# Kernel tuning notes

Hardware: AMD Instinct MI355X
Metric: run time of the kernel (lower is better)

The kernel has to match this reference:

```python
"""Two-layer interleaved hybrid decoder trunk (causal).

Layer 0 uses token mixer A (causal multi-scale pooling, PoolFormer style),
layer 1 uses token mixer B (MoBA block-sparse attention with learned block
choice, QK-norm and rotary). Every layer is a single pre-RMSNorm sub-layer whose
input projection also yields a SiLU gate path (Mamba-block style widening) that
multiplies the mixer output before the output projection.

Inputs:  x (BATCH, SEQ, D_MODEL) float32 plus per-layer weights.
Output:  (BATCH, SEQ, D_MODEL) float32 residual stream after DEPTH layers.
"""
import jax, jax.numpy as jnp
from jax import lax

D_MODEL = 1024
BATCH = 2
SEQ = 8192
DEPTH = 2

EXPAND = 2
D_INNER = EXPAND * D_MODEL
POOL_WINDOWS = (2, 4, 8, 16)
N_POOL_GROUPS = len(POOL_WINDOWS)
POOL_GROUP_DIM = D_INNER // N_POOL_GROUPS
HEAD_DIM = 128
N_HEADS = D_INNER // HEAD_DIM
MOBA_BLOCK = 256
MOBA_TOPK = 3
Q_CHUNK = 16
ROPE_THETA = 10000.0
EPS = 1e-6


def rms_norm(x, g):
    xf = x.astype(jnp.float32)
    y = xf * lax.rsqrt(jnp.mean(xf * xf, axis=-1, keepdims=True) + EPS)
    return (y * g.astype(jnp.float32)).astype(x.dtype)


def rope(x):
    S = x.shape[2]
    inv = ROPE_THETA ** (-jnp.arange(0, HEAD_DIM, 2, dtype=jnp.float32) / HEAD_DIM)
    ang = jnp.arange(S, dtype=jnp.float32)[:, None] * inv[None, :]
    cos, sin = jnp.cos(ang), jnp.sin(ang)
    xf = x.astype(jnp.float32)
    x1, x2 = xf[..., : HEAD_DIM // 2], xf[..., HEAD_DIM // 2:]
    out = jnp.concatenate([x1 * cos - x2 * sin, x2 * cos + x1 * sin], axis=-1)
    return out.astype(x.dtype)


def pool_mixer(u, w_pool, pool_scale):
    B, S, _ = u.shape
    uf = u.astype(jnp.float32).reshape(B, S, N_POOL_GROUPS, POOL_GROUP_DIM)
    cs = jnp.cumsum(uf, axis=1)
    pos = jnp.arange(1, S + 1, dtype=jnp.float32)
    outs = []
    for g, w in enumerate(POOL_WINDOWS):
        cg = cs[:, :, g]
        lag = jnp.pad(cg, ((0, 0), (w, 0), (0, 0)))[:, :S]
        cnt = jnp.minimum(pos, float(w))[None, :, None]
        outs.append((cg - lag) / cnt - uf[:, :, g])
    pooled = jnp.stack(outs, axis=2).astype(u.dtype)
    mixed = jnp.einsum('bsgc,gcd->bsgd', pooled, w_pool).reshape(B, S, D_INNER)
    return mixed * pool_scale


def pool_layer(x, norm_g, w_in, w_pool, pool_scale, w_out):
    h = rms_norm(x, norm_g)
    u, z = jnp.split(h @ w_in, 2, axis=-1)
    y = pool_mixer(u, w_pool, pool_scale) * jax.nn.silu(z)
    return x + y @ w_out


def moba_attention(q, k, v):
    B, H, S, dh = q.shape
    nb = -(-S // MOBA_BLOCK)
    pad = nb * MOBA_BLOCK - S
    kp = jnp.pad(k, ((0, 0), (0, 0), (0, pad), (0, 0)))
    vp = jnp.pad(v, ((0, 0), (0, 0), (0, pad), (0, 0)))
    kb = kp.reshape(B, H, nb, MOBA_BLOCK, dh)
    vb = vp.reshape(B, H, nb, MOBA_BLOCK, dh)
    k_mean = jnp.mean(kb.astype(jnp.float32), axis=3)

    q_blk = jnp.arange(S) // MOBA_BLOCK
    gate = jnp.einsum('bhsd,bhnd->bhsn', q.astype(jnp.float32), k_mean)
    past = jnp.arange(nb)[None, :] < q_blk[:, None]
    gate = jnp.where(past, gate, -jnp.inf)
    n_sel = min(MOBA_TOPK, nb)
    _, sel = lax.top_k(gate, n_sel)
    sel_valid = sel < q_blk[:, None]

    nc = S // Q_CHUNK

    def to_chunks(t):
        return jnp.moveaxis(t.reshape(B, H, nc, Q_CHUNK, *t.shape[3:]), 2, 0)

    scale = HEAD_DIM ** -0.5
    gather = jax.vmap(jax.vmap(lambda blocks, idx: blocks[idx]))

    def chunk_fn(args):
        c, qc, selc, validc = args
        start = c * Q_CHUNK
        own = start // MOBA_BLOCK
        k_own = lax.dynamic_slice_in_dim(kp, own * MOBA_BLOCK, MOBA_BLOCK, axis=2)
        v_own = lax.dynamic_slice_in_dim(vp, own * MOBA_BLOCK, MOBA_BLOCK, axis=2)
        q_pos = start + jnp.arange(Q_CHUNK)
        k_pos = own * MOBA_BLOCK + jnp.arange(MOBA_BLOCK)
        s_own = jnp.einsum('bhqd,bhkd->bhqk', qc, k_own).astype(jnp.float32) * scale
        s_own = jnp.where(k_pos[None, :] <= q_pos[:, None], s_own, -jnp.inf)
        k_sel = gather(kb, selc)
        v_sel = gather(vb, selc)
        s_sel = jnp.einsum('bhqd,bhqnkd->bhqnk', qc, k_sel).astype(jnp.float32) * scale
        s_sel = jnp.where(validc[..., None], s_sel, -jnp.inf)
        s = jnp.concatenate([s_own, s_sel.reshape(B, H, Q_CHUNK, n_sel * MOBA_BLOCK)], axis=-1)
        p = jax.nn.softmax(s, axis=-1).astype(v.dtype)
        p_own = p[..., :MOBA_BLOCK]
        p_sel = p[..., MOBA_BLOCK:].reshape(B, H, Q_CHUNK, n_sel, MOBA_BLOCK)
        return (jnp.einsum('bhqk,bhkd->bhqd', p_own, v_own)
                + jnp.einsum('bhqnk,bhqnkd->bhqd', p_sel, v_sel))

    out = lax.map(chunk_fn, (jnp.arange(nc), to_chunks(q), to_chunks(sel), to_chunks(sel_valid)))
    return jnp.moveaxis(out, 0, 2).reshape(B, H, S, dh)


def moba_layer(x, norm_g, w_in, q_norm, k_norm, w_out):
    B, S, _ = x.shape
    h = rms_norm(x, norm_g)
    q, k, v, z = jnp.split(h @ w_in, 4, axis=-1)

    def heads(t):
        return t.reshape(B, S, N_HEADS, HEAD_DIM).transpose(0, 2, 1, 3)

    q = rope(rms_norm(heads(q), q_norm))
    k = rope(rms_norm(heads(k), k_norm))
    v = heads(v)
    o = moba_attention(q, k, v).transpose(0, 2, 1, 3).reshape(B, S, D_INNER)
    return x + (o * jax.nn.silu(z)) @ w_out


def setup_inputs(seed: int = 0) -> dict:
    key = jax.random.key(seed)
    ks = jax.random.split(key, 12)
    f32 = jnp.float32
    nrm = jax.random.normal
    x = nrm(ks[0], (BATCH, SEQ, D_MODEL), f32)
    norm0 = 1.0 + 0.02 * nrm(ks[1], (D_MODEL,), f32)
    w_in0 = nrm(ks[2], (D_MODEL, 2 * D_INNER), f32) * D_MODEL ** -0.5
    w_pool0 = nrm(ks[3], (N_POOL_GROUPS, POOL_GROUP_DIM, POOL_GROUP_DIM), f32) * POOL_GROUP_DIM ** -0.5
    pool_scale0 = 1.0 + 0.02 * nrm(ks[4], (D_INNER,), f32)
    w_out0 = nrm(ks[5], (D_INNER, D_MODEL), f32) * D_INNER ** -0.5
    norm1 = 1.0 + 0.02 * nrm(ks[6], (D_MODEL,), f32)
    w_in1 = nrm(ks[7], (D_MODEL, 4 * D_INNER), f32) * D_MODEL ** -0.5
    q_norm1 = 1.0 + 0.02 * nrm(ks[8], (HEAD_DIM,), f32)
    k_norm1 = 1.0 + 0.02 * nrm(ks[9], (HEAD_DIM,), f32)
    w_out1 = nrm(ks[10], (D_INNER, D_MODEL), f32) * D_INNER ** -0.5
    return {"x": x,
            "norm0": norm0, "w_in0": w_in0, "w_pool0": w_pool0,
            "pool_scale0": pool_scale0, "w_out0": w_out0,
            "norm1": norm1, "w_in1": w_in1, "q_norm1": q_norm1,
            "k_norm1": k_norm1, "w_out1": w_out1}


def reference(x, norm0, w_in0, w_pool0, pool_scale0, w_out0,
              norm1, w_in1, q_norm1, k_norm1, w_out1):
    layers = (
        (pool_layer, (norm0, w_in0, w_pool0, pool_scale0, w_out0)),
        (moba_layer, (norm1, w_in1, q_norm1, k_norm1, w_out1)),
    )
    for i in range(DEPTH):
        layer_fn, params = layers[i]
        x = layer_fn(x, *params)
    return x
```

## Files before the change

kernel.hip:

```cpp
#include <hip/hip_runtime.h>
#include <hip/hip_cooperative_groups.h>
#include <cstdio>
#include <cstdint>
namespace cg = cooperative_groups;

#define LAS __attribute__((address_space(3)))
typedef unsigned short bf16_t;
typedef short bf16x8 __attribute__((ext_vector_type(8)));
typedef float f32x4 __attribute__((ext_vector_type(4)));
typedef float f32x2 __attribute__((ext_vector_type(2)));
typedef unsigned u32x4 __attribute__((ext_vector_type(4)));
typedef unsigned u32x2 __attribute__((ext_vector_type(2)));

constexpr int SEQ = 8192, NBATCH = 2, M = NBATCH * SEQ, D = 1024, DI = 2048, NH = 16, HD = 128, BLK = 256, NB = SEQ / BLK;
constexpr int NG = 4, HG = NH / NG, GW = HG * HD;
constexpr float EPS = 1e-6f;
constexpr float QSCALE = 0.08838834764831845f * 1.4426950408889634f;

constexpr size_t MiB = 1u << 20;
constexpr size_t WS_CTL = 0, CTL_BYTES = 65536;
constexpr size_t WS_BAR = 8192;
constexpr size_t WS_KMEAN = 1 * MiB;
constexpr size_t WS_SEL = 2 * MiB;
constexpr size_t WS_LPART = 3 * MiB;
// ... 181 lines not shown
    }
};
template <int lda, int ldb> struct MapPlain { __device__ __forceinline__ size_t a_off(const Unit& u) const { return (size_t)u.pm * BM * lda; } __device__ __forceinline__ size_t b_off(const Unit& u) const { return (size_t)u.pn * BM * ldb; } };
struct MapPool { __device__ __forceinline__ size_t a_off(const Unit& u) const { return (size_t)u.pm * BM * DI + (size_t)(u.pn >> 1) * 512; } __device__ __forceinline__ size_t b_off(const Unit& u) const { return (size_t)u.pn * BM * 512; } };
struct MapQkvz { int g; __device__ __forceinline__ size_t a_off(const Unit& u) const { return (size_t)u.pm * BM * D; } __device__ __forceinline__ size_t b_off(const Unit& u) const { return (size_t)((u.pn >> 1) * DI + g * GW + (u.pn & 1) * BM) * D; } };
}

#define XB_TMO      128
#define XB_XCNT(j)  (256  + 64 * (j))
#define XB_XSUB(j)  (1280 + 64 * (j))
#define XB_XGEN(j)  (2304 + 64 * (j))
#define XB_TOP      3328
#define XB_TOPGEN   3392
#define XCD_BAR_WORDS 3456
#define XB_SPIN_CAP (1u << 18)
__device__ __forceinline__ unsigned xb_ld(unsigned* p)              { return __hip_atomic_load(p, __ATOMIC_RELAXED, __HIP_MEMORY_SCOPE_AGENT); }
__device__ __forceinline__ unsigned xb_add(unsigned* p, unsigned v) { return __hip_atomic_fetch_add(p, v, __ATOMIC_RELAXED, __HIP_MEMORY_SCOPE_AGENT); }
__device__ __forceinline__ unsigned xb_xcc_id() { return (unsigned)__builtin_amdgcn_s_getreg((3 << 11) | 20) & 0xFu; }
#define XB_SPIN(cond, bar) do { unsigned _sp = 0; while (cond) { __builtin_amdgcn_s_sleep(1); \
    if ((++_sp & 255u) == 0u) { if (xb_ld(&(bar)[XB_TMO])) break; if (_sp > XB_SPIN_CAP) { atomicAdd(&(bar)[XB_TMO], 1u); break; } } } } while (0)
struct XcdBarrier { unsigned* bar; unsigned x; volatile LAS unsigned* st; };
__device__ __forceinline__ XcdBarrier xcd_barrier_post(unsigned* bar, volatile LAS unsigned* st) {
    XcdBarrier b; b.bar = bar; b.x = xb_xcc_id(); b.st = st;
    if (threadIdx.x == 0) (void)xb_add(&bar[XB_XCNT(b.x)], 1u);
    return b;
}
__device__ __forceinline__ void xcd_barrier_complete(unsigned* bar, unsigned x, unsigned& nloc, unsigned& nx) {
    const unsigned G = gridDim.x * gridDim.y * gridDim.z;
    unsigned sum, cnt, mine, sp = 0u;
    for (;;) {
        sum = 0u; cnt = 0u; mine = 0u;
#pragma unroll
        for (unsigned j = 0; j < 16; ++j) { const unsigned c = xb_ld(&bar[XB_XCNT(j)]); sum += c; cnt += (c > 0u) ? 1u : 0u; mine = (j == x) ? c : mine; }
        if (sum == G) break;
        __builtin_amdgcn_s_sleep(1);
        if ((++sp & 255u) == 0u) { if (xb_ld(&bar[XB_TMO])) break; if (sp > XB_SPIN_CAP) { atomicAdd(&bar[XB_TMO], 1u); break; } }
    }
    nloc = mine > 0u ? mine : 1u; nx = cnt > 0u ? cnt : 1u;
}
__device__ __forceinline__ void xcd_barrier(const XcdBarrier& b) {
    asm volatile("s_waitcnt vmcnt(0)" ::: "memory");
    __syncthreads();
    if (threadIdx.x == 0) {
        unsigned* bar = b.bar;
        __builtin_amdgcn_s_waitcnt(0);
        unsigned nloc = b.st[0], nx = b.st[1];
        if (nloc == 0u) { xcd_barrier_complete(bar, b.x, nloc, nx); b.st[0] = nloc; b.st[1] = nx; }
        const unsigned old = xb_add(&bar[XB_XSUB(b.x)], 1u);
        const unsigned gen = old / nloc;
        if (old + 1u == (gen + 1u) * nloc) {
            __builtin_amdgcn_fence(__ATOMIC_RELEASE, "agent");
            asm volatile("s_waitcnt vmcnt(0)" ::: "memory");
            const unsigned og = xb_add(&bar[XB_TOP], 1u);
            const unsigned tg = og / nx;
            if (og + 1u == (tg + 1u) * nx) xb_add(&bar[XB_TOPGEN], 1u);
            else XB_SPIN(xb_ld(&bar[XB_TOPGEN]) == tg, bar);
            __builtin_amdgcn_fence(__ATOMIC_ACQUIRE, "agent");
            xb_add(&bar[XB_XGEN(b.x)], 1u);
            asm volatile("s_waitcnt vmcnt(0)" ::: "memory");
        } else {
            XB_SPIN(xb_ld(&bar[XB_XGEN(b.x)]) == gen, bar);
            __builtin_amdgcn_fence(__ATOMIC_ACQUIRE, "agent");
            asm volatile("s_waitcnt vmcnt(0)" ::: "memory");
        }
    }
    __syncthreads();
}

struct Args { const float* in[11]; float* out; unsigned char* ws; int ph_lo, ph_hi, coop, pad; };

__device__ __forceinline__ void transpose_item(const float* W, int K, int N, bf16_t* WT, LAS float* scr, int item, int lane) {
    const int nblk = N / 32, kb = item / nblk, nb = item % nblk, k0 = 64 * kb, n0 = 32 * nb;
#pragma unroll 8
    for (int i = 0; i < 32; ++i) { const int kk = 2 * i + (lane >> 5); scr[kk * 33 + (lane & 31)] = W[(size_t)(k0 + kk) * N + n0 + (lane & 31)]; }
    asm volatile("s_waitcnt lgkmcnt(0)" ::: "memory");
    const int c = lane & 7;
#pragma unroll
    for (int j = 0; j < 4; ++j) { const int n = (lane >> 3) + 8 * j; const LAS float* s = scr + (8 * c) * 33 + n;
        u32x4 o; o.x = cvt_pk_bf16(s[0 * 33], s[1 * 33]); o.y = cvt_pk_bf16(s[2 * 33], s[3 * 33]); o.z = cvt_pk_bf16(s[4 * 33], s[5 * 33]); o.w = cvt_pk_bf16(s[6 * 33], s[7 * 33]);
        *(u32x4*)(WT + (size_t)(n0 + n) * K + k0 + 8 * c) = o; }
    asm volatile("s_waitcnt lgkmcnt(0)" ::: "memory");
}
__device__ __forceinline__ void rms_row(const float* xrow, const float* gain, bf16_t* orow, int lane) {
    const f32x4* xr = (const f32x4*)xrow + lane; const f32x4* gr = (const f32x4*)gain + lane;
    f32x4 v[4]; float s = 0.f;
#pragma unroll
    for (int j = 0; j < 4; ++j) { v[j] = xr[64 * j]; s += (v[j].x * v[j].x + v[j].y * v[j].y) + (v[j].z * v[j].z + v[j].w * v[j].w); }
    const float rstd = 1.0f / sqrtf(wave_sum(s) * (1.f / D) + EPS);
    u32x2* o8 = (u32x2*)orow + lane;
#pragma unroll
    for (int j = 0; j < 4; ++j) { const f32x4 gg = gr[64 * j]; u32x2 w; w.x = cvt_pk_bf16(v[j].x * rstd * gg.x, v[j].y * rstd * gg.y); w.y = cvt_pk_bf16(v[j].z * rstd * gg.z, v[j].w * rstd * gg.w); o8[64 * j] = w; }
}
__device__ __forceinline__ void rope_entry(int idx, f32x2* tab) {
    const int pos = idx >> 6, i = idx & 63;
    const float inv = (float)exp2(-(double)(2 * i) * (13.287712379549449 / 128.0));
    const float angf = (float)pos * inv;
    const double a = (double)angf; const double q = rint(a * 0.6366197723675814); const double r = a - q * 1.5707963267948966;
    const double r2 = r * r;
    double sn = r * (1.0 - r2 / 6.0 * (1.0 - r2 / 20.0 * (1.0 - r2 / 42.0 * (1.0 - r2 / 72.0 * (1.0 - r2 / 110.0 * (1.0 - r2 / 156.0))))));
    double cs = 1.0 - r2 / 2.0 * (1.0 - r2 / 12.0 * (1.0 - r2 / 30.0 * (1.0 - r2 / 56.0 * (1.0 - r2 / 90.0 * (1.0 - r2 / 132.0)))));
    const int qi = ((int)q) & 3;
    double c2, s2;
    if (qi == 0) { c2 = cs; s2 = sn; } else if (qi == 1) { c2 = -sn; s2 = cs; } else if (qi == 2) { c2 = -cs; s2 = -sn; } else { c2 = sn; s2 = -cs; }
    tab[idx] = (f32x2){(float)c2, (float)s2};
}

__global__ void __launch_bounds__(NTHREADS, 2) mega_fwd(Args args) {
    extern __shared__ __attribute__((aligned(16))) unsigned char lds_raw[];
    LAS unsigned char* lds = (LAS unsigned char*)lds_raw;
    cg::grid_group grid = cg::this_grid();
    const int G = gridDim.x, bx = blockIdx.x;
    volatile LAS unsigned* bst = (volatile LAS unsigned*)(lds + LDS_BYTES - 16);
    if (threadIdx.x < 4) bst[threadIdx.x] = 0u;
    __syncthreads();
    XcdBarrier xbar; xbar.bar = (unsigned*)(args.ws + WS_BAR); xbar.x = 0; xbar.st = bst;
    if (args.coop) xbar = xcd_barrier_post((unsigned*)(args.ws + WS_BAR), bst);
    unsigned char* ws = args.ws;
#define XIN (args.in[0])
#define norm0 (args.in[1])
#define w_in0 (args.in[2])
#define w_pool0 (args.in[3])
#define pool_scale0 (args.in[4])
#define w_out0 (args.in[5])
#define norm1 (args.in[6])
#define w_in1 (args.in[7])
#define q_norm1 (args.in[8])
#define k_norm1 (args.in[9])
#define w_out1 (args.in[10])
    float* out = args.out;
#define WIN0 ((bf16_t*)(ws + WS_WIN0))
#define WP ((bf16_t*)(ws + WS_WP))
#define WOUT0 ((bf16_t*)(ws + WS_WOUT0))
#define WIN1 ((bf16_t*)(ws + WS_WIN1))
#define WOUT1 ((bf16_t*)(ws + WS_WOUT1))
#define H0 ((bf16_t*)(ws + WS_H0))
#define POOLED ((bf16_t*)(ws + WS_POOLED))
#define U ((bf16_t*)(ws + WS_U))
#define SZ0 ((bf16_t*)(ws + WS_SZ0))
#define H1 ((bf16_t*)(ws + WS_H1))
#define QG ((bf16_t*)(ws + WS_QG))
#define KG ((bf16_t*)(ws + WS_KG))
#define VG ((bf16_t*)(ws + WS_VG))
#define SZG ((bf16_t*)(ws + WS_SZG))
#define OPART ((bf16_t*)(ws + WS_OPART))
#define AT ((bf16_t*)(ws + WS_A))
#define KMEAN ((float*)(ws + WS_KMEAN))
#define SEL ((unsigned*)(ws + WS_SEL))
#define LPART ((float*)(ws + WS_LPART))
#define TAB ((f32x2*)(ws + WS_TAB))
#define LIST ((unsigned short*)(ws + WS_LIST))
#define CNT ((unsigned*)(ws + WS_CTL))
    const int lo = args.ph_lo, hi = args.ph_hi;
#define IN(k) (lo <= (k) && (k) < hi)
#define SYNC(k) do { if (IN(k) && IN((k) + 1) && args.coop) { if ((k) == 0) grid.sync(); else xcd_barrier(xbar); } } while (0)
    {
        if (IN(0) && (PH_MASK & 1)) {
            int tid = threadIdx.x; asm volatile("" : "+v"(tid)); const int lane = tid & 63, wave = __builtin_amdgcn_readfirstlane(tid >> 6); (void)lane; (void)wave;
            LAS float* scr = (LAS float*)(lds + wave * 16384);
            const int gw = bx * 8 + wave, NGW = G * 8;
            constexpr int I0 = (D / 64) * (2 * DI / 32), IP = (512 / 64) * (512 / 32), I1 = (DI / 64) * (D / 32), I2 = (D / 64) * (4 * DI / 32), I3 = I1;
            constexpr int NITEMS = I0 + 4 * IP + I1 + I2 + I3;
            for (int it = gw; it < NITEMS; it += NGW) {
                int r = it;
                if (r < I0) { transpose_item(w_in0, D, 2 * DI, WIN0, scr, r, lane); continue; } r -= I0;
                if (r < 4 * IP) { const int gp = r / IP; transpose_item(w_pool0 + (size_t)gp * 512 * 512, 512, 512, WP + (size_t)gp * 512 * 512, scr, r - gp * IP, lane); continue; } r -= 4 * IP;
                if (r < I1) { transpose_item(w_out0, DI, D, WOUT0, scr, r, lane); continue; } r -= I1;
                if (r < I2) { transpose_item(w_in1, D, 4 * DI, WIN1, scr, r, lane); continue; } r -= I2;
                transpose_item(w_out1, DI, D, WOUT1, scr, r, lane);
            }
            for (int idx = bx * NTHREADS + tid; idx < SEQ * 64; idx += G * NTHREADS) rope_entry(idx, TAB);
            for (int m = gw; m < M; m += NGW) rms_row(XIN + (size_t)m * D, norm0, H0 + (size_t)m * D, lane);
        }
        SYNC(0);
        if (IN(1) && (PH_MASK & 2)) {
            int tid = threadIdx.x; asm volatile("" : "+v"(tid)); const int lane = tid & 63, wave = __builtin_amdgcn_readfirstlane(tid >> 6); (void)lane; (void)wave;
            pg8::Gemm<D, D, D> g{H0, WIN0}; pg8::StaticOrder S; S.init(M, 2 * DI, G, bx);
            pg8::EpiSplit<DI, 8, 1> E{U, SZ0, U, U}; pg8::MapPlain<D, D> MP;
            pg8::gemm_phase(lds, g, S, MP, E);
        }
        SYNC(1);
        if (IN(2) && (PH_MASK & 4)) {
            int tid = threadIdx.x; asm volatile("" : "+v"(tid)); const int lane = tid & 63, wave = __builtin_amdgcn_readfirstlane(tid >> 6); (void)lane; (void)wave;
            const int cgp = tid & 255, hh = tid >> 8, col = cgp * 8, w = 2 << (cgp >> 6);
            for (int unit = bx; unit < M / 64; unit += G) {
                const int r0 = unit * 64 + hh * 32, p0 = r0 & (SEQ - 1);
                float sum[8];
#pragma unroll
                for (int e = 0; e < 8; ++e) sum[e] = 0.f;
                for (int i = 1; i < w; ++i) { if (p0 - i >= 0) { const u32x4 v = *(const u32x4*)(U + (size_t)(r0 - i) * DI + col);
                    sum[0] += bf_lo(v.x); sum[1] += bf_hi(v.x); sum[2] += bf_lo(v.y); sum[3] += bf_hi(v.y); sum[4] += bf_lo(v.z); sum[5] += bf_hi(v.z); sum[6] += bf_lo(v.w); sum[7] += bf_hi(v.w); } }
                for (int t = 0; t < 32; ++t) {
                    const int p = p0 + t; const u32x4 v = *(const u32x4*)(U + (size_t)(r0 + t) * DI + col);
                    float c[8] = {bf_lo(v.x), bf_hi(v.x), bf_lo(v.y), bf_hi(v.y), bf_lo(v.z), bf_hi(v.z), bf_lo(v.w), bf_hi(v.w)};
                    const float rc = 1.0f / (float)((p + 1) < w ? (p + 1) : w);
                    float o[8];
#pragma unroll
                    for (int e = 0; e < 8; ++e) { sum[e] += c[e]; o[e] = sum[e] * rc - c[e]; }
                    u32x4 wv; wv.x = cvt_pk_bf16(o[0], o[1]); wv.y = cvt_pk_bf16(o[2], o[3]); wv.z = cvt_pk_bf16(o[4], o[5]); wv.w = cvt_pk_bf16(o[6], o[7]);
                    *(u32x4*)(POOLED + (size_t)(r0 + t) * DI + col) = wv;
                    if (p - w + 1 >= 0) { const u32x4 q = *(const u32x4*)(U + (size_t)(r0 + t - w + 1) * DI + col);
                        sum[0] -= bf_lo(q.x); sum[1] -= bf_hi(q.x); sum[2] -= bf_lo(q.y); sum[3] -= bf_hi(q.y); sum[4] -= bf_lo(q.z); sum[5] -= bf_hi(q.z); sum[6] -= bf_lo(q.w); sum[7] -= bf_hi(q.w); }
                }
            }
        }
        SYNC(2);
        if (IN(3) && (PH_MASK & 8)) {
            int tid = threadIdx.x; asm volatile("" : "+v"(tid)); const int lane = tid & 63, wave = __builtin_amdgcn_readfirstlane(tid >> 6); (void)lane; (void)wave;
            pg8::Gemm<DI, 512, 512> g{POOLED, WP}; pg8::StaticOrder S; S.init(M, DI, G, bx);
            pg8::EpiGate E{U, SZ0, pool_scale0}; pg8::MapPool MP;
            pg8::gemm_phase(lds, g, S, MP, E);
        }
        SYNC(3);
        if (IN(4) && (PH_MASK & 16)) {
            int tid = threadIdx.x; asm volatile("" : "+v"(tid)); const int lane = tid & 63, wave = __builtin_amdgcn_readfirstlane(tid >> 6); (void)lane; (void)wave;
            pg8::Gemm<DI, DI, DI> g{U, WOUT0}; pg8::StaticOrder S; S.init(M, D, G, bx);
            pg8::EpiRes E{XIN, out}; pg8::MapPlain<DI, DI> MP;
            pg8::gemm_phase(lds, g, S, MP, E);
        }
        SYNC(4);
        if (IN(5) && (PH_MASK & 32)) {
            int tid = threadIdx.x; asm volatile("" : "+v"(tid)); const int lane = tid & 63, wave = __builtin_amdgcn_readfirstlane(tid >> 6); (void)lane; (void)wave;
            const int gw = bx * 8 + wave, NGW = G * 8;
            for (int m = gw; m < M; m += NGW) rms_row(out + (size_t)m * D, norm1, H1 + (size_t)m * D, lane);
        }
        SYNC(5);
#pragma unroll
        for (int g = 0; g < NG; ++g) {
            const int pb = 6 + 5 * g;
            if (IN(pb) && (PH_MASK & 64)) {
            int tid = threadIdx.x; asm volatile("" : "+v"(tid)); const int lane = tid & 63, wave = __builtin_amdgcn_readfirstlane(tid >> 6); (void)lane; (void)wave;
                pg8::Gemm<D, D, D> gm{H1, WIN1}; pg8::StaticOrder S; S.init(M, 4 * GW, G, bx);
                pg8::EpiSplit<GW, 2, 3> E{QG, KG, VG, SZG}; pg8::MapQkvz MP{g};
                pg8::gemm_phase(lds, gm, S, MP, E);
            }
            SYNC(pb);
            if (IN(pb + 1) && (PH_MASK & 128)) {
            int tid = threadIdx.x; asm volatile("" : "+v"(tid)); const int lane = tid & 63, wave = __builtin_amdgcn_readfirstlane(tid >> 6); (void)lane; (void)wave;
                LAS float* wsum = (LAS float*)lds;
                const int j8 = (lane & 7) * 8, rsub = lane >> 3;
                f32x4 gq[4], gk[4];
                gq[0] = *(const f32x4*)(q_norm1 + j8); gq[1] = *(const f32x4*)(q_norm1 + j8 + 4); gq[2] = *(const f32x4*)(q_norm1 + 64 + j8); gq[3] = *(const f32x4*)(q_norm1 + 68 + j8);
                gk[0] = *(const f32x4*)(k_norm1 + j8); gk[1] = *(const f32x4*)(k_norm1 + j8 + 4); gk[2] = *(const f32x4*)(k_norm1 + 64 + j8); gk[3] = *(const f32x4*)(k_norm1 + 68 + j8);
#pragma unroll 1
                for (int unit = bx; unit < 8 * NB; unit += G) {
                    const int bh = unit >> 5, n = unit & 31, b = bh >> 2, hl = bh & 3;
                    float ks[16];
#pragma unroll
                    for (int e = 0; e < 16; ++e) ks[e] = 0.f;
#pragma unroll 1
                    for (int hb = 0; hb < 2; ++hb) {
                    u32x4 ka[2], kc[2], qa[2], qc[2]; f32x4 tb[2][4];
#pragma unroll
                    for (int it = 0; it < 2; ++it) {
                        const int pos = n * BLK + wave * 32 + (hb * 2 + it) * 8 + rsub;
                        const size_t off = (size_t)(b * SEQ + pos) * GW + hl * HD + j8;
                        ka[it] = *(const u32x4*)(KG + off); kc[it] = *(const u32x4*)(KG + off + 64);
                        qa[it] = *(const u32x4*)(QG + off); qc[it] = *(const u32x4*)(QG + off + 64);
                        const f32x4* tp = (const f32x4*)(TAB + pos * 64 + j8);
                        tb[it][0] = tp[0]; tb[it][1] = tp[1]; tb[it][2] = tp[2]; tb[it][3] = tp[3];
                    }
#pragma unroll
                    for (int it = 0; it < 2; ++it) {
                        const int pos = n * BLK + wave * 32 + (hb * 2 + it) * 8 + rsub;
                        const size_t off = (size_t)(b * SEQ + pos) * GW + hl * HD + j8;
                        float cs[8], sn[8];
#pragma unroll
                        for (int e = 0; e < 4; ++e) { cs[2 * e] = tb[it][e].x; sn[2 * e] = tb[it][e].y; cs[2 * e + 1] = tb[it][e].z; sn[2 * e + 1] = tb[it][e].w; }
#pragma unroll
                        for (int which = 0; which < 2; ++which) {
                            const u32x4 va = which == 0 ? ka[it] : qa[it], vc = which == 0 ? kc[it] : qc[it];
                            float x1[8] = {bf_lo(va.x), bf_hi(va.x), bf_lo(va.y), bf_hi(va.y), bf_lo(va.z), bf_hi(va.z), bf_lo(va.w), bf_hi(va.w)};
                            float x2[8] = {bf_lo(vc.x), bf_hi(vc.x), bf_lo(vc.y), bf_hi(vc.y), bf_lo(vc.z), bf_hi(vc.z), bf_lo(vc.w), bf_hi(vc.w)};
                            float ss = 0.f;
#pragma unroll
                            for (int e = 0; e < 8; ++e) ss += x1[e] * x1[e] + x2[e] * x2[e];
                            ss += __shfl_xor(ss, 1); ss += __shfl_xor(ss, 2); ss += __shfl_xor(ss, 4);
                            const float rstd = (which == 0 ? 1.0f : QSCALE) / sqrtf(ss * (1.f / HD) + EPS);
                            float o1[8], o2[8];
#pragma unroll
                            for (int e = 0; e < 8; ++e) {
                                const float g1 = which == 0 ? gk[e >> 2][e & 3] : gq[e >> 2][e & 3], g2 = which == 0 ? gk[2 + (e >> 2)][e & 3] : gq[2 + (e >> 2)][e & 3];
                                const float y1 = x1[e] * rstd * g1, y2 = x2[e] * rstd * g2;
                                o1[e] = y1 * cs[e] - y2 * sn[e]; o2[e] = y2 * cs[e] + y1 * sn[e];
                                if (which == 0) { ks[e] += o1[e]; ks[8 + e] += o2[e]; }
                            }
                            u32x4 w1, w2;
                            w1.x = cvt_pk_bf16(o1[0], o1[1]); w1.y = cvt_pk_bf16(o1[2], o1[3]); w1.z = cvt_pk_bf16(o1[4], o1[5]); w1.w = cvt_pk_bf16(o1[6], o1[7]);
                            w2.x = cvt_pk_bf16(o2[0], o2[1]); w2.y = cvt_pk_bf16(o2[2], o2[3]); w2.z = cvt_pk_bf16(o2[4], o2[5]); w2.w = cvt_pk_bf16(o2[6], o2[7]);
                            bf16_t* dstp = which == 0 ? KG : QG;
                            *(u32x4*)(dstp + off) = w1; *(u32x4*)(dstp + off + 64) = w2;
                        }
                    }
                    }
#pragma unroll
                    for (int e = 0; e < 16; ++e) { float v = ks[e]; v += __shfl_xor(v, 8); v += __shfl_xor(v, 16); v += __shfl_xor(v, 32); ks[e] = v; }
                    if (lane < 8) {
#pragma unroll
                        for (int e = 0; e < 8; ++e) { wsum[wave * 128 + j8 + e] = ks[e]; wsum[wave * 128 + 64 + j8 + e] = ks[8 + e]; }
                    }
                    __syncthreads();
                    if (tid < 128) { float sv = 0.f;
#pragma unroll
                        for (int w8 = 0; w8 < 8; ++w8) sv += wsum[w8 * 128 + tid];
                        KMEAN[((size_t)(g * 8 + bh) * NB + n) * HD + tid] = sv * (1.f / BLK); }
                    __syncthreads();
                }
            }
            SYNC(pb + 1);
            if (IN(pb + 2) && (PH_MASK & 256)) {
            int tid = threadIdx.x; asm volatile("" : "+v"(tid)); const int lane = tid & 63, wave = __builtin_amdgcn_readfirstlane(tid >> 6); (void)lane; (void)wave;
                LAS float* km = (LAS float*)lds;
                LAS float* mv = (LAS float*)(lds + 16384);
                LAS int* mi = (LAS int*)(lds + 16384 + 3072);
                LAS unsigned* lcnt = (LAS unsigned*)(lds + 16384 + 6144);
                LAS unsigned* lbase = lcnt + 32;
                if (tid < 32) lcnt[tid] = 0u;
                __syncthreads();
#pragma unroll 1
                for (int unit = bx; unit < 8 * NB; unit += G) {
                    const int bh = unit >> 5, qb = unit & 31, b = bh >> 2, hl = bh & 3;
                    const int qi = tid & 255, hf = tid >> 8;
                    const int s = qb * BLK + qi; const size_t mrow = (size_t)b * SEQ + s;
                    if (qb > 0) {
                        u32x4 qv[16];
#pragma unroll
                        for (int c = 0; c < 16; ++c) qv[c] = *(const u32x4*)(QG + mrow * GW + hl * HD + c * 8);
                        for (int c = tid; c < qb * 32; c += NTHREADS) *(LAS f32x4*)(km + c * 4) = *(const f32x4*)(KMEAN + (size_t)(g * 8 + bh) * NB * HD + c * 4);
                        __syncthreads();
                        float v0 = -INFINITY, v1 = -INFINITY, v2 = -INFINITY; int i0 = 255, i1 = 255, i2 = 255;
#pragma unroll 1
                        for (int n = hf; n < qb; n += 2) {
                            float acc = 0.f;
#pragma unroll
                            for (int c = 0; c < 16; ++c) { const f32x4 ka = *(const LAS f32x4*)(km + n * 128 + c * 8), kb = *(const LAS f32x4*)(km + n * 128 + c * 8 + 4);
                                acc += bf_lo(qv[c].x) * ka.x + bf_hi(qv[c].x) * ka.y + bf_lo(qv[c].y) * ka.z + bf_hi(qv[c].y) * ka.w + bf_lo(qv[c].z) * kb.x + bf_hi(qv[c].z) * kb.y + bf_lo(qv[c].w) * kb.z + bf_hi(qv[c].w) * kb.w; }
                            if (acc > v0) { v2 = v1; i2 = i1; v1 = v0; i1 = i0; v0 = acc; i0 = n; }
                            else if (acc > v1) { v2 = v1; i2 = i1; v1 = acc; i1 = n; }
                            else if (acc > v2) { v2 = acc; i2 = n; }
                        }
                        if (hf == 1) { mv[qi * 3] = v0; mv[qi * 3 + 1] = v1; mv[qi * 3 + 2] = v2; mi[qi * 3] = i0; mi[qi * 3 + 1] = i1; mi[qi * 3 + 2] = i2; }
                        __syncthreads();
                        unsigned rk0 = 0, rk1 = 0, rk2 = 0;
                        if (hf == 0) {
#pragma unroll
                            for (int e = 0; e < 3; ++e) { const float acc = mv[qi * 3 + e]; const int n = mi[qi * 3 + e];
                                if (n < 255) {
                                    const bool g0 = acc > v0 || (acc == v0 && n < i0), g1 = acc > v1 || (acc == v1 && n < i1), g2 = acc > v2 || (acc == v2 && n < i2);
                                    if (g0) { v2 = v1; i2 = i1; v1 = v0; i1 = i0; v0 = acc; i0 = n; }
                                    else if (g1) { v2 = v1; i2 = i1; v1 = acc; i1 = n; }
                                    else if (g2) { v2 = acc; i2 = n; }
                                } }
                            SEL[mrow * NH + g * HG + hl] = (unsigned)i0 | ((unsigned)i1 << 8) | ((unsigned)i2 << 16);
                            if (i0 < 255) rk0 = atomicAdd((unsigned*)&lcnt[i0], 1u);
                            if (i1 < 255) rk1 = atomicAdd((unsigned*)&lcnt[i1], 1u);
                            if (i2 < 255) rk2 = atomicAdd((unsigned*)&lcnt[i2], 1u);
                        }
                        __syncthreads();
                        if (tid < 32) { const unsigned c = lcnt[tid]; lbase[tid] = c ? atomicAdd(&CNT[g * 256 + bh * NB + tid], c) : 0u; lcnt[tid] = 0u; }
                        __syncthreads();
                        if (hf == 0) {
                            if (i0 < 255) LIST[(size_t)(bh * NB + i0) * SEQ + lbase[i0] + rk0] = (unsigned short)(s | (0 << 13));
                            if (i1 < 255) LIST[(size_t)(bh * NB + i1) * SEQ + lbase[i1] + rk1] = (unsigned short)(s | (1 << 13));
                            if (i2 < 255) LIST[(size_t)(bh * NB + i2) * SEQ + lbase[i2] + rk2] = (unsigned short)(s | (2 << 13));
                        }
                        __syncthreads();
                    } else if (hf == 0) {
                        SEL[mrow * NH + g * HG + hl] = 0x00ffffffu;
                    }
                }
            }
            SYNC(pb + 2);
            if (IN(pb + 3) && (PH_MASK & 512)) {
            int tid = threadIdx.x; asm volatile("" : "+v"(tid)); const int lane = tid & 63, wave = __builtin_amdgcn_readfirstlane(tid >> 6); (void)lane; (void)wave;
                LAS unsigned char* Ks = lds;
                LAS unsigned char* Vt = lds + 256 * 272;
                LAS int* pre = (LAS int*)(lds + 256 * 272 + 128 * 528);
                LAS float* red = (LAS float*)(lds + 256 * 272 + 128 * 528 + 2048);
                {
                    float mq = 0.f, mk = 0.f;
                    if (tid < 128) { mq = fabsf(q_norm1[tid]); mk = fabsf(k_norm1[tid]); }
#pragma unroll
                    for (int o = 1; o < 64; o <<= 1) { mq = fmaxf(mq, __shfl_xor(mq, o)); mk = fmaxf(mk, __shfl_xor(mk, o)); }
                    if (lane == 0) { red[wave * 2] = mq; red[wave * 2 + 1] = mk; }
                    if (tid < 256) pre[tid + 1] = 1 + (int)((CNT[g * 256 + tid] + 255u) >> 8);
                    if (tid == 0) pre[0] = 0;
                    __syncthreads();
                    if (tid == 0) { int a = 0; for (int i = 1; i <= 256; ++i) { a += pre[i]; pre[i] = a; } }
                    __syncthreads();
                }
                const float MSH = 128.0f * QSCALE * fmaxf(red[0], red[2]) * fmaxf(red[1], red[3]) * 1.02f;
                const int total = pre[256];
                const int fr = lane & 15, fq = lane >> 4;
                const int istart = (int)(((long)total * bx) / G), iend = (int)(((long)total * (bx + 1)) / G);
                int cur_li = -1;
#pragma unroll 1
                for (int item = istart; item < iend; ++item) {
                    int loi = 0, hii = 256;
                    while (hii - loi > 1) { const int mid = (loi + hii) >> 1; if (pre[mid] <= item) loi = mid; else hii = mid; }
                    const int li = loi, c = item - pre[li], bh = li >> 5, n = li & 31, b = bh >> 2, hl = bh & 3;
                    const int cnt = (int)CNT[g * 256 + li];
                    const size_t rowbase = (size_t)b * SEQ;
                    const bool restage = (li != cur_li); cur_li = li;
                    if (restage) {
                    __syncthreads();
                    for (int cc = tid; cc < 256 * 16; cc += NTHREADS) { const int r = cc >> 4, c16 = cc & 15;
                        *(LAS u32x4*)(Ks + r * 272 + c16 * 16) = *(const u32x4*)(KG + (rowbase + n * BLK + r) * GW + hl * HD + c16 * 8); }
                    for (int task = tid; task < 1024; task += NTHREADS) {
                        const int a = (task & 15) | ((task >> 5) & 3) << 4, cch = ((task >> 4) & 1) | ((task >> 7) << 1);
                        u32x4 v[4];
#pragma unroll
                        for (int kk = 0; kk < 4; ++kk) v[kk] = *(const u32x4*)(VG + (rowbase + n * BLK + a * 4 + kk) * GW + hl * HD + cch * 8);
#pragma unroll
                        for (int e = 0; e < 4; ++e) {
                            const unsigned w0 = e == 0 ? v[0].x : e == 1 ? v[0].y : e == 2 ? v[0].z : v[0].w, w1 = e == 0 ? v[1].x : e == 1 ? v[1].y : e == 2 ? v[1].z : v[1].w;
                            const unsigned w2 = e == 0 ? v[2].x : e == 1 ? v[2].y : e == 2 ? v[2].z : v[2].w, w3 = e == 0 ? v[3].x : e == 1 ? v[3].y : e == 2 ? v[3].z : v[3].w;
                            u32x2 lo2, hi2;
                            lo2.x = (w0 & 0xffffu) | (w1 << 16); lo2.y = (w2 & 0xffffu) | (w3 << 16);
                            hi2.x = (w0 >> 16) | (w1 & 0xffff0000u); hi2.y = (w2 >> 16) | (w3 & 0xffff0000u);
                            *(LAS u32x2*)(Vt + (cch * 8 + 2 * e) * 528 + a * 8) = lo2;
                            *(LAS u32x2*)(Vt + (cch * 8 + 2 * e + 1) * 528 + a * 8) = hi2;
                        }
                    }
                    }
                    int qpos[2], qslot[2]; bool qok[2];
                    bf16x8 qf[2][4];
#pragma unroll
                    for (int t = 0; t < 2; ++t) {
                        const int ridx = wave * 32 + t * 16 + fr;
                        if (c == 0) { qpos[t] = n * BLK + ridx; qslot[t] = 3; qok[t] = true; }
                        else { const int lidx = (c - 1) * 256 + ridx; qok[t] = lidx < cnt; const unsigned e = LIST[(size_t)li * SEQ + (qok[t] ? lidx : 0)]; qpos[t] = e & 8191; qslot[t] = e >> 13; }
                        const bf16_t* qp = QG + (rowbase + qpos[t]) * GW + hl * HD + fq * 8;
#pragma unroll
                        for (int ks = 0; ks < 4; ++ks) qf[t][ks] = *(const bf16x8*)(qp + ks * 32);
                    }
                    if (restage) __syncthreads();
                    f32x4 oacc[2][8], lacc[2];
#pragma unroll
                    for (int t = 0; t < 2; ++t) { lacc[t] = (f32x4){0.f, 0.f, 0.f, 0.f};
#pragma unroll
                        for (int dt = 0; dt < 8; ++dt) oacc[t][dt] = (f32x4){0.f, 0.f, 0.f, 0.f}; }
                    const int qrel0 = qpos[0] - n * BLK, qrel1 = qpos[1] - n * BLK;
                    const int kg_end = (c == 0) ? wave + 1 : 8;
                    const bf16x8 ones = {0x3F80, 0x3F80, 0x3F80, 0x3F80, 0x3F80, 0x3F80, 0x3F80, 0x3F80};
                    bf16x8 kf[2][4];
#pragma unroll
                    for (int kt = 0; kt < 2; ++kt)
#pragma unroll
                        for (int ks = 0; ks < 4; ++ks) kf[kt][ks] = *(const LAS bf16x8*)(Ks + (kt * 16 + fr) * 272 + ks * 64 + fq * 16);
#pragma unroll 1
                    for (int kg = 0; kg < kg_end; ++kg) {
                        u32x2 va[8], vb[8];
#pragma unroll
                        for (int dt = 0; dt < 8; ++dt) { va[dt] = *(const LAS u32x2*)(Vt + (dt * 16 + fr) * 528 + kg * 64 + fq * 8); vb[dt] = *(const LAS u32x2*)(Vt + (dt * 16 + fr) * 528 + kg * 64 + 32 + fq * 8); }
                        __builtin_amdgcn_sched_barrier(0);
                        f32x4 sacc[2][2];
#pragma unroll
                        for (int kt = 0; kt < 2; ++kt) { sacc[kt][0] = (f32x4){-MSH, -MSH, -MSH, -MSH}; sacc[kt][1] = (f32x4){-MSH, -MSH, -MSH, -MSH}; }
#pragma unroll
                        for (int ks = 0; ks < 4; ++ks)
#pragma unroll
                            for (int kt = 0; kt < 2; ++kt) {
                                sacc[kt][0] = __builtin_amdgcn_mfma_f32_16x16x32_bf16(kf[kt][ks], qf[0][ks], sacc[kt][0], 0, 0, 0);
                                sacc[kt][1] = __builtin_amdgcn_mfma_f32_16x16x32_bf16(kf[kt][ks], qf[1][ks], sacc[kt][1], 0, 0, 0); }
                        __builtin_amdgcn_sched_barrier(0);
                        if (kg + 1 < kg_end) {
#pragma unroll
                            for (int kt = 0; kt < 2; ++kt)
#pragma unroll
                                for (int ks = 0; ks < 4; ++ks) kf[kt][ks] = *(const LAS bf16x8*)(Ks + ((kg + 1) * 32 + kt * 16 + fr) * 272 + ks * 64 + fq * 16);
                        }
                        bf16x8 pb[2];
                        if (c == 0 && kg == wave) {
#pragma unroll
                            for (int t = 0; t < 2; ++t) {
                                float p[8];
#pragma unroll
                                for (int kt = 0; kt < 2; ++kt)
#pragma unroll
                                    for (int j = 0; j < 4; ++j) { float pv = __builtin_amdgcn_exp2f(sacc[kt][t][j]);
                                        const int key = kg * 32 + kt * 16 + fq * 4 + j; if (key > (t == 0 ? qrel0 : qrel1)) pv = 0.f;
                                        p[kt * 4 + j] = pv; }
                                u32x4 w; w.x = cvt_pk_bf16(p[0], p[1]); w.y = cvt_pk_bf16(p[2], p[3]); w.z = cvt_pk_bf16(p[4], p[5]); w.w = cvt_pk_bf16(p[6], p[7]);
                                pb[t] = __builtin_bit_cast(bf16x8, w);
                            }
                        } else {
#pragma unroll
                            for (int t = 0; t < 2; ++t) {
                                u32x4 w;
                                w.x = cvt_pk_bf16(__builtin_amdgcn_exp2f(sacc[0][t][0]), __builtin_amdgcn_exp2f(sacc[0][t][1])); w.y = cvt_pk_bf16(__builtin_amdgcn_exp2f(sacc[0][t][2]), __builtin_amdgcn_exp2f(sacc[0][t][3]));
                                w.z = cvt_pk_bf16(__builtin_amdgcn_exp2f(sacc[1][t][0]), __builtin_amdgcn_exp2f(sacc[1][t][1])); w.w = cvt_pk_bf16(__builtin_amdgcn_exp2f(sacc[1][t][2]), __builtin_amdgcn_exp2f(sacc[1][t][3]));
                                pb[t] = __builtin_bit_cast(bf16x8, w);
                            }
                        }
                        __builtin_amdgcn_sched_barrier(0);
                        lacc[0] = __builtin_amdgcn_mfma_f32_16x16x32_bf16(ones, pb[0], lacc[0], 0, 0, 0);
                        lacc[1] = __builtin_amdgcn_mfma_f32_16x16x32_bf16(ones, pb[1], lacc[1], 0, 0, 0);
#pragma unroll
                        for (int dt = 0; dt < 8; ++dt) {
                            u32x4 vv; vv.x = va[dt].x; vv.y = va[dt].y; vv.z = vb[dt].x; vv.w = vb[dt].y; const bf16x8 vf = __builtin_bit_cast(bf16x8, vv);
                            oacc[0][dt] = __builtin_amdgcn_mfma_f32_16x16x32_bf16(vf, pb[0], oacc[0][dt], 0, 0, 0);
                            oacc[1][dt] = __builtin_amdgcn_mfma_f32_16x16x32_bf16(vf, pb[1], oacc[1][dt], 0, 0, 0);
                        }
                    }
#pragma unroll
                    for (int t = 0; t < 2; ++t) {
                        const float l = lacc[t][0];
                        if (qok[t]) {
                            const size_t pair = (rowbase + qpos[t]) * HG + hl;
                            bf16_t* op = OPART + (pair * 4 + qslot[t]) * HD + fq * 4;
#pragma unroll
                            for (int dt = 0; dt < 8; ++dt) { u32x2 w; w.x = cvt_pk_bf16(oacc[t][dt][0], oacc[t][dt][1]); w.y = cvt_pk_bf16(oacc[t][dt][2], oacc[t][dt][3]); *(u32x2*)(op + dt * 16) = w; }
                            if (fq == 0) LPART[pair * 4 + qslot[t]] = l;
                        }
                    }
                }
            }
            SYNC(pb + 3);
            if (IN(pb + 4) && (PH_MASK & 1024)) {
            int tid = threadIdx.x; asm volatile("" : "+v"(tid)); const int lane = tid & 63, wave = __builtin_amdgcn_readfirstlane(tid >> 6); (void)lane; (void)wave;
                for (int idx = bx * NTHREADS + tid; idx < M * HG * 16; idx += G * NTHREADS) {
                    const int pair = idx >> 4, ch = idx & 15, m = pair >> 2, hl = pair & 3;
                    const unsigned sel = SEL[(size_t)m * NH + g * HG + hl];
                    float o[8]; float l = LPART[(size_t)pair * 4 + 3];
                    { const u32x4 v = *(const u32x4*)(OPART + ((size_t)pair * 4 + 3) * HD + ch * 8);
                      o[0] = bf_lo(v.x); o[1] = bf_hi(v.x); o[2] = bf_lo(v.y); o[3] = bf_hi(v.y); o[4] = bf_lo(v.z); o[5] = bf_hi(v.z); o[6] = bf_lo(v.w); o[7] = bf_hi(v.w); }
#pragma unroll
                    for (int e = 0; e < 3; ++e) if (((sel >> (8 * e)) & 0xffu) != 0xffu) {
                        const u32x4 v = *(const u32x4*)(OPART + ((size_t)pair * 4 + e) * HD + ch * 8); l += LPART[(size_t)pair * 4 + e];
                        o[0] += bf_lo(v.x); o[1] += bf_hi(v.x); o[2] += bf_lo(v.y); o[3] += bf_hi(v.y); o[4] += bf_lo(v.z); o[5] += bf_hi(v.z); o[6] += bf_lo(v.w); o[7] += bf_hi(v.w); }
                    const float rl = 1.0f / l;
                    const u32x4 z = *(const u32x4*)(SZG + (size_t)m * GW + hl * HD + ch * 8);
                    u32x4 w; w.x = cvt_pk_bf16(o[0] * rl * bf_lo(z.x), o[1] * rl * bf_hi(z.x)); w.y = cvt_pk_bf16(o[2] * rl * bf_lo(z.y), o[3] * rl * bf_hi(z.y));
                    w.z = cvt_pk_bf16(o[4] * rl * bf_lo(z.z), o[5] * rl * bf_hi(z.z)); w.w = cvt_pk_bf16(o[6] * rl * bf_lo(z.w), o[7] * rl * bf_hi(z.w));
                    *(u32x4*)(AT + (size_t)m * DI + g * GW + hl * HD + ch * 8) = w;
                }
            }
            SYNC(pb + 4);
        }
        if (IN(6 + 5 * NG) && (PH_MASK & 2048)) {
            int tid = threadIdx.x; asm volatile("" : "+v"(tid)); const int lane = tid & 63, wave = __builtin_amdgcn_readfirstlane(tid >> 6); (void)lane; (void)wave;
            pg8::Gemm<DI, DI, DI> gm{AT, WOUT1}; pg8::StaticOrder S; S.init(M, D, G, bx);
            pg8::EpiRes E{out, out}; pg8::MapPlain<DI, DI> MP;
            pg8::gemm_phase(lds, gm, S, MP, E);
        }
    }
}

constexpr int NPHASES = 6 + 5 * NG + 1;

extern "C" void kernel_launch(void* const* d_in, const int* in_sizes, int n_in, void* d_out, int out_size, void* d_ws, size_t ws_size, hipStream_t stream) {
    static int grid = 0;
    if (grid == 0) {
        int dev = 0, cus = 0, per_cu = 0;
        hipGetDevice(&dev);
        hipDeviceGetAttribute(&cus, hipDeviceAttributeMultiprocessorCount, dev);
        hipFuncSetAttribute((const void*)mega_fwd, hipFuncAttributeMaxDynamicSharedMemorySize, LDS_BYTES);
        hipOccupancyMaxActiveBlocksPerMultiprocessor(&per_cu, (const void*)mega_fwd, NTHREADS, LDS_BYTES);
        if (per_cu < 1) { fprintf(stderr, "kernel_launch: occupancy query says %d blocks per CU\n", per_cu); per_cu = 1; }
        grid = cus;
        if (ws_size < WS_END) fprintf(stderr, "kernel_launch: workspace too small: %zu < %zu\n", ws_size, (size_t)WS_END);
    }
    hipMemsetAsync((char*)d_ws + WS_CTL, 0, CTL_BYTES, stream);
    Args a{};
    for (int i = 0; i < 11; ++i) a.in[i] = (const float*)d_in[i];
    a.out = (float*)d_out; a.ws = (unsigned char*)d_ws; a.pad = 0;
#if defined(MK_PER_PHASE)
    for (int ph = 0; ph < NPHASES; ++ph) { a.ph_lo = ph; a.ph_hi = ph + 1; a.coop = 0; hipLaunchKernelGGL(mega_fwd, dim3(grid), dim3(NTHREADS), LDS_BYTES, stream, a); }
#else
    a.ph_lo = 0; a.ph_hi = NPHASES; a.coop = 1;
    void* kargs[] = {&a};
    hipError_t e = hipLaunchCooperativeKernel((const void*)mega_fwd, dim3(grid), dim3(NTHREADS), kargs, LDS_BYTES, stream);
    if (e != hipSuccess) fprintf(stderr, "cooperative launch failed: %s (grid %d)\n", hipGetErrorString(e), grid);
#endif
}
```

Before: 1.298 ms.

## Fold MoBA combine into next group's QKV phase and gate partials in attention epilogue

Removes one grid-wide phase and barrier per head group. The combine of attention partials for group g-1 now runs at the start of group g's QKV GEMM phase, and the last group's combine gets its own phase before the output projection. The SiLU gate multiply moves from the combine step into the attention epilogue, which scales each partial before it is written. This adds gate loads in the attention kernel, and the per-phase barrier selection now keys on args.coop==2.

```diff
diff --git a/kernel.hip b/kernel.hip
--- a/kernel.hip
+++ b/kernel.hip
@@ -357,7 +357,7 @@
 #define CNT ((unsigned*)(ws + WS_CTL))
     const int lo = args.ph_lo, hi = args.ph_hi;
 #define IN(k) (lo <= (k) && (k) < hi)
-#define SYNC(k) do { if (IN(k) && IN((k) + 1) && args.coop) { if ((k) == 0) grid.sync(); else xcd_barrier(xbar); } } while (0)
+#define SYNC(k) do { if (IN(k) && IN((k) + 1) && args.coop) { if (args.coop == 2) grid.sync(); else xcd_barrier(xbar); } } while (0)
     {
         if (IN(0) && (PH_MASK & 1)) {
             int tid = threadIdx.x; asm volatile("" : "+v"(tid)); const int lane = tid & 63, wave = __builtin_amdgcn_readfirstlane(tid >> 6); (void)lane; (void)wave;
@@ -431,9 +431,26 @@
         SYNC(5);
 #pragma unroll
         for (int g = 0; g < NG; ++g) {
-            const int pb = 6 + 5 * g;
+            const int pb = 6 + 4 * g;
             if (IN(pb) && (PH_MASK & 64)) {
             int tid = threadIdx.x; asm volatile("" : "+v"(tid)); const int lane = tid & 63, wave = __builtin_amdgcn_readfirstlane(tid >> 6); (void)lane; (void)wave;
+                if (g > 0) { const int gc = g - 1;
+                for (int idx = bx * NTHREADS + tid; idx < M * HG * 16; idx += G * NTHREADS) {
+                    const int pair = idx >> 4, ch = idx & 15, m = pair >> 2, hl = pair & 3;
+                    const unsigned sel = SEL[(size_t)m * NH + gc * HG + hl];
+                    float o[8]; float l = LPART[(size_t)pair * 4 + 3];
+                    { const u32x4 v = *(const u32x4*)(OPART + ((size_t)pair * 4 + 3) * HD + ch * 8);
+                      o[0] = bf_lo(v.x); o[1] = bf_hi(v.x); o[2] = bf_lo(v.y); o[3] = bf_hi(v.y); o[4] = bf_lo(v.z); o[5] = bf_hi(v.z); o[6] = bf_lo(v.w); o[7] = bf_hi(v.w); }
+#pragma unroll
+                    for (int e = 0; e < 3; ++e) if (((sel >> (8 * e)) & 0xffu) != 0xffu) {
+                        const u32x4 v = *(const u32x4*)(OPART + ((size_t)pair * 4 + e) * HD + ch * 8); l += LPART[(size_t)pair * 4 + e];
+                        o[0] += bf_lo(v.x); o[1] += bf_hi(v.x); o[2] += bf_lo(v.y); o[3] += bf_hi(v.y); o[4] += bf_lo(v.z); o[5] += bf_hi(v.z); o[6] += bf_lo(v.w); o[7] += bf_hi(v.w); }
+                    const float rl = 1.0f / l;
+                                        u32x4 w; w.x = cvt_pk_bf16(o[0] * rl, o[1] * rl); w.y = cvt_pk_bf16(o[2] * rl, o[3] * rl);
+                    w.z = cvt_pk_bf16(o[4] * rl, o[5] * rl); w.w = cvt_pk_bf16(o[6] * rl, o[7] * rl);
+                    *(u32x4*)(AT + (size_t)m * DI + gc * GW + hl * HD + ch * 8) = w;
+                }
+                }
                 pg8::Gemm<D, D, D> gm{H1, WIN1}; pg8::StaticOrder S; S.init(M, 4 * GW, G, bx);
                 pg8::EpiSplit<GW, 2, 3> E{QG, KG, VG, SZG}; pg8::MapQkvz MP{g};
                 pg8::gemm_phase(lds, gm, S, MP, E);
@@ -713,19 +730,25 @@
                         if (qok[t]) {
                             const size_t pair = (rowbase + qpos[t]) * HG + hl;
                             bf16_t* op = OPART + (pair * 4 + qslot[t]) * HD + fq * 4;
-#pragma unroll
-                            for (int dt = 0; dt < 8; ++dt) { u32x2 w; w.x = cvt_pk_bf16(oacc[t][dt][0], oacc[t][dt][1]); w.y = cvt_pk_bf16(oacc[t][dt][2], oacc[t][dt][3]); *(u32x2*)(op + dt * 16) = w; }
+                            const bf16_t* zp = SZG + (rowbase + qpos[t]) * GW + hl * HD + fq * 4;
+                            u32x2 zz[8];
+#pragma unroll
+                            for (int dt = 0; dt < 8; ++dt) zz[dt] = *(const u32x2*)(zp + dt * 16);
+#pragma unroll
+                            for (int dt = 0; dt < 8; ++dt) { u32x2 w; w.x = cvt_pk_bf16(oacc[t][dt][0] * bf_lo(zz[dt].x), oacc[t][dt][1] * bf_hi(zz[dt].x)); w.y = cvt_pk_bf16(oacc[t][dt][2] * bf_lo(zz[dt].y), oacc[t][dt][3] * bf_hi(zz[dt].y)); *(u32x2*)(op + dt * 16) = w; }
                             if (fq == 0) LPART[pair * 4 + qslot[t]] = l;
                         }
                     }
                 }
             }
             SYNC(pb + 3);
-            if (IN(pb + 4) && (PH_MASK & 1024)) {
-            int tid = threadIdx.x; asm volatile("" : "+v"(tid)); const int lane = tid & 63, wave = __builtin_amdgcn_readfirstlane(tid >> 6); (void)lane; (void)wave;
+        }
+        if (IN(6 + 4 * NG) && (PH_MASK & 1024)) {
+            int tid = threadIdx.x; asm volatile("" : "+v"(tid)); const int lane = tid & 63, wave = __builtin_amdgcn_readfirstlane(tid >> 6); (void)lane; (void)wave;
+            { const int gc = NG - 1;
                 for (int idx = bx * NTHREADS + tid; idx < M * HG * 16; idx += G * NTHREADS) {
                     const int pair = idx >> 4, ch = idx & 15, m = pair >> 2, hl = pair & 3;
-                    const unsigned sel = SEL[(size_t)m * NH + g * HG + hl];
+                    const unsigned sel = SEL[(size_t)m * NH + gc * HG + hl];
                     float o[8]; float l = LPART[(size_t)pair * 4 + 3];
                     { const u32x4 v = *(const u32x4*)(OPART + ((size_t)pair * 4 + 3) * HD + ch * 8);
                       o[0] = bf_lo(v.x); o[1] = bf_hi(v.x); o[2] = bf_lo(v.y); o[3] = bf_hi(v.y); o[4] = bf_lo(v.z); o[5] = bf_hi(v.z); o[6] = bf_lo(v.w); o[7] = bf_hi(v.w); }
@@ -734,15 +757,14 @@
                         const u32x4 v = *(const u32x4*)(OPART + ((size_t)pair * 4 + e) * HD + ch * 8); l += LPART[(size_t)pair * 4 + e];
                         o[0] += bf_lo(v.x); o[1] += bf_hi(v.x); o[2] += bf_lo(v.y); o[3] += bf_hi(v.y); o[4] += bf_lo(v.z); o[5] += bf_hi(v.z); o[6] += bf_lo(v.w); o[7] += bf_hi(v.w); }
                     const float rl = 1.0f / l;
-                    const u32x4 z = *(const u32x4*)(SZG + (size_t)m * GW + hl * HD + ch * 8);
-                    u32x4 w; w.x = cvt_pk_bf16(o[0] * rl * bf_lo(z.x), o[1] * rl * bf_hi(z.x)); w.y = cvt_pk_bf16(o[2] * rl * bf_lo(z.y), o[3] * rl * bf_hi(z.y));
-                    w.z = cvt_pk_bf16(o[4] * rl * bf_lo(z.z), o[5] * rl * bf_hi(z.z)); w.w = cvt_pk_bf16(o[6] * rl * bf_lo(z.w), o[7] * rl * bf_hi(z.w));
-                    *(u32x4*)(AT + (size_t)m * DI + g * GW + hl * HD + ch * 8) = w;
+                                        u32x4 w; w.x = cvt_pk_bf16(o[0] * rl, o[1] * rl); w.y = cvt_pk_bf16(o[2] * rl, o[3] * rl);
+                    w.z = cvt_pk_bf16(o[4] * rl, o[5] * rl); w.w = cvt_pk_bf16(o[6] * rl, o[7] * rl);
+                    *(u32x4*)(AT + (size_t)m * DI + gc * GW + hl * HD + ch * 8) = w;
                 }
             }
-            SYNC(pb + 4);
-        }
-        if (IN(6 + 5 * NG) && (PH_MASK & 2048)) {
+        }
+        SYNC(6 + 4 * NG);
+        if (IN(7 + 4 * NG) && (PH_MASK & 2048)) {
             int tid = threadIdx.x; asm volatile("" : "+v"(tid)); const int lane = tid & 63, wave = __builtin_amdgcn_readfirstlane(tid >> 6); (void)lane; (void)wave;
             pg8::Gemm<DI, DI, DI> gm{AT, WOUT1}; pg8::StaticOrder S; S.init(M, D, G, bx);
             pg8::EpiRes E{out, out}; pg8::MapPlain<DI, DI> MP;
@@ -751,7 +773,7 @@
     }
 }
 
-constexpr int NPHASES = 6 + 5 * NG + 1;
+constexpr int NPHASES = 6 + 4 * NG + 2;
 
 extern "C" void kernel_launch(void* const* d_in, const int* in_sizes, int n_in, void* d_out, int out_size, void* d_ws, size_t ws_size, hipStream_t stream) {
     static int grid = 0;
```

Result: no change. 1.273 ms (-1.9%).
